# Kernel tuning notes

Hardware: AMD Instinct MI355X
Metric: run time of the kernel (lower is better)

The kernel has to match this reference:

```python
import math
import jax, jax.numpy as jnp
from jax import lax

D_MODEL = 1024
BATCH = 32
SEQ = 256
DEPTH = 2
DEC_BATCH = 8
DEC_SEQ = 4096

GRID_W = 64
N_EVEN = (DEPTH + 1) // 2
N_ODD = DEPTH // 2
EPS = 1e-6
A_WIDTH = D_MODEL // 2
A_HEADS = 4
A_DK = A_WIDTH // A_HEADS
A_DV = A_WIDTH // A_HEADS
CHUNK = 64
B_WIDTH = D_MODEL // 2
S5_GROUP = 16
S5_GROUPS = B_WIDTH // S5_GROUP
S5_P = 64
C_WIDTH = D_MODEL
CONV_W = 3
EVEN_IN = 5 * A_WIDTH + 2 * B_WIDTH
EVEN_SPLITS = (A_WIDTH, 2 * A_WIDTH, 3 * A_WIDTH, 4 * A_WIDTH, 5 * A_WIDTH, 5 * A_WIDTH + B_WIDTH)
ODD_IN = 4 * C_WIDTH


F32 = jnp.float32


def _rmsnorm(x, g):
    xf = x.astype(F32)
    y = xf * lax.rsqrt(jnp.mean(xf * xf, axis=-1, keepdims=True) + EPS) * g.astype(F32)
    return y.astype(x.dtype)


def _adaln(cvec, w, b):
    m = jnp.dot(jax.nn.silu(cvec.astype(F32)), w.astype(F32)) + b.astype(F32)
    return jnp.split(m, 3, axis=-1)


def _modulate(h, shift, scale):
    return (h.astype(F32) * (1.0 + scale[:, None, :]) + shift[:, None, :]).astype(h.dtype)


def _hgrn2_chunk_scan(q, k, v, logf, s0):
    bsz, L, H, _ = q.shape
    n = L // CHUNK

    def to_chunks(t):
        return t.reshape(bsz, n, CHUNK, H, t.shape[-1]).transpose(1, 0, 3, 2, 4)

    mask = jnp.tril(jnp.ones((CHUNK, CHUNK), dtype=bool))[:, :, None]

    def step(S, inp):
        qc, kc, vc, gc = inp
        b = jnp.cumsum(gc, axis=2)
        diff = b[:, :, :, None, :] - b[:, :, None, :, :]
        decay = jnp.exp(jnp.where(mask, diff, -jnp.inf))
        scores = jnp.einsum('bhtk,bhtsk,bhsk->bhts', qc, decay, kc)
        o = (jnp.einsum('bhts,bhsv->bhtv', scores, vc)
             + jnp.einsum('bhtk,bhkv->bhtv', qc * jnp.exp(b), S))
        b_last = b[:, :, -1:, :]
        S_new = (jnp.exp(b_last[:, :, 0, :])[..., None] * S
                 + jnp.einsum('bhsk,bhsv->bhkv', kc * jnp.exp(b_last - b), vc))
        return S_new, o

    S_fin, o = lax.scan(step, s0, (to_chunks(q), to_chunks(k), to_chunks(v), to_chunks(logf)))
    o = o.transpose(1, 0, 3, 2, 4).reshape(bsz, L, H, v.shape[-1])
    return o, S_fin


def _hgrn2_dir(q, f_pre, v, lb, s0):
    f = lb + (1.0 - lb) * jax.nn.sigmoid(f_pre)
    heads = lambda t: t.reshape(t.shape[0], t.shape[1], A_HEADS, -1)
    return _hgrn2_chunk_scan(heads(q), heads(1.0 - f), heads(v), heads(jnp.log(f)), s0)


def _complex_affine_combine(e1, e2):
    a1r, a1i, b1r, b1i = e1
    a2r, a2i, b2r, b2i = e2
    return (a2r * a1r - a2i * a1i,
            a2r * a1i + a2i * a1r,
            a2r * b1r - a2i * b1i + b2r,
            a2r * b1i + a2i * b1r + b2i)


def _s5_mixer(u, lam_re, lam_im, log_dt, b_re, b_im, c_re, c_im, d_skip, w_glu, b_glu, x0_re, x0_im):
    bsz, L, _ = u.shape
    uf = u.reshape(bsz, L, S5_GROUPS, S5_GROUP)
    dt = jnp.exp(log_dt)[..., None]
    mag = jnp.exp(lam_re * dt)
    lbar_re = mag * jnp.cos(lam_im * dt)
    lbar_im = mag * jnp.sin(lam_im * dt)
    den = lam_re * lam_re + lam_im * lam_im
    coef_re = ((lbar_re - 1.0) * lam_re + lbar_im * lam_im) / den
    coef_im = (lbar_im * lam_re - (lbar_re - 1.0) * lam_im) / den
    bb_re = coef_re[..., None] * b_re - coef_im[..., None] * b_im
    bb_im = coef_re[..., None] * b_im + coef_im[..., None] * b_re

    def one_dir(d, useq):
        lr, li = lbar_re[d], lbar_im[d]
        xr0, xi0 = x0_re[:, d], x0_im[:, d]
        bu_re = jnp.einsum('blgs,gps->blgp', useq, bb_re[d])
        bu_im = jnp.einsum('blgs,gps->blgp', useq, bb_im[d])
        bu_re = bu_re.at[:, 0].add(lr * xr0 - li * xi0)
        bu_im = bu_im.at[:, 0].add(lr * xi0 + li * xr0)
        a_re = jnp.broadcast_to(lr, bu_re.shape)
        a_im = jnp.broadcast_to(li, bu_im.shape)
        _, _, xr, xi = lax.associative_scan(_complex_affine_combine, (a_re, a_im, bu_re, bu_im), axis=1)
        y = jnp.einsum('blgp,gsp->blgs', xr, c_re[d]) - jnp.einsum('blgp,gsp->blgs', xi, c_im[d])
        return y, xr[:, -1], xi[:, -1]

    y_f, xr_f, xi_f = one_dir(0, uf)
    y_b, xr_b, xi_b = one_dir(1, uf[:, ::-1])
    y = y_f + y_b[:, ::-1] + d_skip.reshape(S5_GROUPS, S5_GROUP) * uf
    y = jax.nn.gelu(y.reshape(bsz, L, B_WIDTH))
    y = y * jax.nn.sigmoid(jnp.dot(y, w_glu) + b_glu)
    return y, jnp.stack([xr_f, xr_b], axis=1), jnp.stack([xi_f, xi_b], axis=1)


def _even_mixer(h, w_in, w_out, lb, hgrn_g, lam_re, lam_im, log_dt, b_re, b_im, c_re, c_im,
                d_skip, w_glu, b_glu, s_hgrn, s_re, s_im):
    bsz, L, _ = h.shape
    z = jnp.dot(h, w_in).astype(F32)
    q, f_fw, f_bw, v, g_a, u, g_b = jnp.split(z, EVEN_SPLITS, axis=-1)
    s_hgrn = s_hgrn.astype(F32)
    o_f, s_f = _hgrn2_dir(q, f_fw, v, lb, s_hgrn[:, 0])
    o_b, s_b = _hgrn2_dir(q[:, ::-1], f_bw[:, ::-1], v[:, ::-1], lb, s_hgrn[:, 1])
    o = o_f + o_b[:, ::-1]
    o = o * lax.rsqrt(jnp.mean(o * o, axis=-1, keepdims=True) + EPS) * hgrn_g.astype(F32).reshape(A_HEADS, A_DV)
    o_a = o.reshape(bsz, L, A_WIDTH) * jax.nn.silu(g_a)
    y_b, n_re, n_im = _s5_mixer(u, lam_re.astype(F32), lam_im.astype(F32), log_dt.astype(F32),
                                b_re.astype(F32), b_im.astype(F32), c_re.astype(F32), c_im.astype(F32),
                                d_skip.astype(F32), w_glu.astype(F32), b_glu.astype(F32),
                                s_re.astype(F32), s_im.astype(F32))
    o_b2 = y_b * jax.nn.silu(g_b)
    out = jnp.dot(jnp.concatenate([o_a, o_b2], axis=-1).astype(h.dtype), w_out)
    return out, jnp.stack([s_f, s_b], axis=1), n_re, n_im


def _row_conv(z, w, b, rows):
    bsz, L, ch = z.shape
    zr = z.reshape(bsz * rows, L // rows, ch)
    zp = jnp.pad(zr, ((0, 0), (1, 1), (0, 0)))
    out = w[0] * zp[:, :-2] + w[1] * zp[:, 1:-1] + w[2] * zp[:, 2:] + b
    return out.reshape(bsz, L, ch)


def _odd_mixer(h, w_in, w_out, conv_w, conv_b, rows):
    z = jnp.dot(h, w_in).astype(F32)
    bg, cg, v, g = jnp.split(z, 4, axis=-1)
    y = bg * _row_conv(cg * v, conv_w.astype(F32), conv_b.astype(F32), rows)
    return jnp.dot((y * jax.nn.silu(g)).astype(h.dtype), w_out)


def setup_inputs(seed: int = 0) -> dict:
    key = jax.random.key(seed)
    ks = jax.random.split(key, 32)
    D = D_MODEL
    nrm = lambda k, shape, s: jax.random.normal(k, shape, F32) * s
    G, P, S = S5_GROUPS, S5_P, S5_GROUP
    n_idx = jnp.arange(P, dtype=F32)
    return {
        "x_prompt": nrm(ks[0], (BATCH, SEQ, D), 1.0),
        "x_sample": nrm(ks[1], (DEC_BATCH, DEC_SEQ, D), 1.0),
        "state_hgrn": nrm(ks[2], (DEC_BATCH, N_EVEN, 2, A_HEADS, A_DK, A_DV), 0.5),
        "state_s5_re": nrm(ks[3], (DEC_BATCH, N_EVEN, 2, G, P), 0.1),
        "state_s5_im": nrm(ks[4], (DEC_BATCH, N_EVEN, 2, G, P), 0.1),
        "c": nrm(ks[5], (DEC_BATCH, D), 1.0),
        "c_ctx": nrm(ks[6], (D,), 1.0),
        "norm_g": 1.0 + nrm(ks[7], (DEPTH, D), 0.05),
        "w_mod": nrm(ks[8], (DEPTH, D, 3 * D), 0.5 * D ** -0.5),
        "b_mod": nrm(ks[9], (DEPTH, 3 * D), 0.02),
        "w_in_even": nrm(ks[10], (N_EVEN, D, EVEN_IN), D ** -0.5),
        "w_out_even": nrm(ks[11], (N_EVEN, A_WIDTH + B_WIDTH, D), (A_WIDTH + B_WIDTH) ** -0.5),
        "lb_logits": nrm(ks[12], (N_EVEN + 1, A_WIDTH), 0.5),
        "hgrn_norm_g": 1.0 + nrm(ks[13], (N_EVEN, A_WIDTH), 0.05),
        "s5_lam_re": -0.5 + nrm(ks[14], (N_EVEN, 2, G, P), 0.01),
        "s5_lam_im": jnp.pi * n_idx + nrm(ks[15], (N_EVEN, 2, G, P), 0.01),
        "s5_log_dt": jax.random.uniform(ks[16], (N_EVEN, 2, G), F32, math.log(1e-3), math.log(1e-1)),
        "s5_b_re": nrm(ks[17], (N_EVEN, 2, G, P, S), (2 * S) ** -0.5),
        "s5_b_im": nrm(ks[18], (N_EVEN, 2, G, P, S), (2 * S) ** -0.5),
        "s5_c_re": nrm(ks[19], (N_EVEN, 2, G, S, P), P ** -0.5),
        "s5_c_im": nrm(ks[20], (N_EVEN, 2, G, S, P), P ** -0.5),
        "s5_d": nrm(ks[21], (N_EVEN, B_WIDTH), 1.0),
        "w_glu": nrm(ks[22], (N_EVEN, B_WIDTH, B_WIDTH), B_WIDTH ** -0.5),
        "b_glu": nrm(ks[23], (N_EVEN, B_WIDTH), 0.02),
        "w_in_odd": nrm(ks[24], (N_ODD, D, ODD_IN), D ** -0.5),
        "w_out_odd": nrm(ks[25], (N_ODD, C_WIDTH, D), C_WIDTH ** -0.5),
        "conv_w": nrm(ks[26], (N_ODD, CONV_W, C_WIDTH), CONV_W ** -0.5),
        "conv_b": nrm(ks[27], (N_ODD, C_WIDTH), 0.02),
        "final_norm_g": 1.0 + nrm(ks[28], (D,), 0.05),
    }


def reference(x_prompt, x_sample, state_hgrn, state_s5_re, state_s5_im, c, c_ctx, norm_g, w_mod, b_mod,
              w_in_even, w_out_even, lb_logits, hgrn_norm_g, s5_lam_re, s5_lam_im, s5_log_dt,
              s5_b_re, s5_b_im, s5_c_re, s5_c_im, s5_d, w_glu, b_glu, w_in_odd, w_out_odd,
              conv_w, conv_b, final_norm_g):
    rows = x_sample.shape[1] // GRID_W
    n_ctx = x_prompt.shape[0]
    lb_all = jnp.cumsum(jax.nn.softmax(lb_logits.astype(F32), axis=0), axis=0)
    zero_hgrn = jnp.zeros((n_ctx, 2, A_HEADS, A_DK, A_DV), F32)
    zero_s5 = jnp.zeros((n_ctx, 2, S5_GROUPS, S5_P), F32)
    yp, ys = x_prompt, x_sample
    st_hgrn, st_re, st_im = [], [], []
    for l in range(DEPTH):
# ... rest of the reference not shown
```

## Files before the change

### kernel.hip

```cpp
#include <hip/hip_runtime.h>
#include <hip/hip_cooperative_groups.h>
#include <cstdio>
#include <cstdint>
namespace cg = cooperative_groups;
#ifndef MK_COOP
#define MK_COOP 1
#endif

namespace pg8 {
#define PG8_LAS __attribute__((address_space(3)))
typedef unsigned short bf16_t;
typedef short bf16x8 __attribute__((ext_vector_type(8)));
typedef float f32x4 __attribute__((ext_vector_type(4)));
typedef unsigned u32x4 __attribute__((ext_vector_type(4)));
constexpr int BM = 256, BK = 64, HALF = 128, HTB = HALF * BK * 2  , STAGE_BYTES = 8 * HTB, NXCD = 8, WGM = 8;

__host__ __device__ __forceinline__ int lds_byte(int r, int c) { const int st = (r >> 4) * 2 + (c >> 5), rr = r & 15, cc = c & 31, ob = rr * 64 + cc * 2; return st * 1024 + (ob ^ (((ob >> 9) & 1) << 5)); }
__host__ __device__ __forceinline__ void stage_rc(int b, int& R, int& C) { const int st = b / 1024, sb = b % 1024, swz = sb ^ (((sb >> 9) & 1) << 5); R = (st >> 1) * 16 + swz / 64; C = (st & 1) * 32 + (swz % 64) / 2; }
__host__ __device__ __forceinline__ int perm32(int rho) { const int n = rho >> 4, i = rho & 15; return 8 * (i >> 2) + 4 * n + (i & 3); }

struct Unit { int pm, pn; };
struct Gemm { const bf16_t* A; const bf16_t* Bt; int M, N, K; };

struct StaticOrder {
// ... 102 lines not shown
#undef PG8_STAGE
#undef PG8_LDA
#undef PG8_LDB
#undef PG8_MMA
#undef PG8_WAIT_V
#undef PG8_WAIT_L
#undef PG8_BAR
#undef PG8_SCHED
}
}


#define LAS __attribute__((address_space(3)))
typedef unsigned short bf16_t;
typedef short bf16x8 __attribute__((ext_vector_type(8)));
typedef short s16x4 __attribute__((ext_vector_type(4)));
typedef float f32x4 __attribute__((ext_vector_type(4)));
typedef float f32x16 __attribute__((ext_vector_type(16)));
typedef unsigned u32x4 __attribute__((ext_vector_type(4)));
typedef unsigned u32x2 __attribute__((ext_vector_type(2)));

constexpr int D = 1024, MP = 8192, MS = 32768, M = 40960, NZ = 3584;
constexpr int ZQ = 0, ZF = 512, ZV = 1536, ZGA = 2048, ZU = 2560, ZGB = 3072;
constexpr float EPS = 1e-6f;
constexpr size_t MiB = 1u << 20;
constexpr size_t WS_MOD = 1 * MiB;
constexpr size_t WS_BSEG = 1 * MiB + 512 * 1024;
constexpr size_t WS_WIN_E = 2 * MiB;
constexpr size_t WS_WOUT_E = 10 * MiB;
constexpr size_t WS_WGLU = 12 * MiB;
constexpr size_t WS_WIN_O = 13 * MiB;
constexpr size_t WS_WOUT_O = 21 * MiB;
constexpr size_t WS_XLOC = 23 * MiB;
constexpr size_t WS_H = 32 * MiB;
constexpr size_t WS_Z = 112 * MiB;
constexpr size_t WS_A2 = 392 * MiB;
constexpr size_t WS_YBF = 472 * MiB;
constexpr size_t WS_END = 512 * MiB;
constexpr size_t OUT_YS = (size_t)MP * D, OUT_SH = (size_t)M * D, OUT_SRE = OUT_SH + 32 * 2 * 4 * 128 * 128, OUT_SIM = OUT_SRE + 32 * 2 * 32 * 64;

struct Params { const float* in[29]; float* out; unsigned char* ws; int ph_lo, ph_hi, li, pad; };
enum { I_XP = 0, I_XS, I_SH, I_SRE, I_SIM, I_C, I_CCTX, I_NORMG, I_WMOD, I_BMOD, I_WINE, I_WOUTE, I_LB, I_HG, I_LRE, I_LIM, I_LDT, I_BRE, I_BIM, I_CRE, I_CIM, I_S5D, I_WGLU, I_BGLU, I_WINO, I_WOUTO, I_CW, I_CB, I_FNG };

__device__ __forceinline__ float bf2f(unsigned x) { return __uint_as_float(x << 16); }
__device__ __forceinline__ float bflo(unsigned w) { return __uint_as_float(w << 16); }
__device__ __forceinline__ float bfhi(unsigned w) { return __uint_as_float(w & 0xffff0000u); }
typedef __bf16 bf16v2 __attribute__((ext_vector_type(2)));
__device__ __forceinline__ unsigned pk2(float lo, float hi) { bf16v2 v; v[0] = (__bf16)lo; v[1] = (__bf16)hi; return __builtin_bit_cast(unsigned, v); }
__device__ __forceinline__ float fsigmoid(float x) { return __builtin_amdgcn_rcpf(1.0f + __expf(-x)); }
__device__ __forceinline__ float fsilu(float x) { return x * fsigmoid(x); }
__device__ __forceinline__ float wave_sum(float v) {
#pragma unroll
    for (int o = 1; o < 64; o <<= 1) v += __shfl_xor(v, o);
    return v;
}
__device__ __forceinline__ void unpack8(const u32x4 w, float (&f)[8]) {
    f[0] = bflo(w.x); f[1] = bfhi(w.x); f[2] = bflo(w.y); f[3] = bfhi(w.y); f[4] = bflo(w.z); f[5] = bfhi(w.z); f[6] = bflo(w.w); f[7] = bfhi(w.w);
}
__device__ __forceinline__ u32x4 pack8(const float (&f)[8]) { u32x4 w; w.x = pk2(f[0], f[1]); w.y = pk2(f[2], f[3]); w.z = pk2(f[4], f[5]); w.w = pk2(f[6], f[7]); return w; }
#define LDS_WAIT() asm volatile("s_waitcnt lgkmcnt(0)" ::: "memory")

using pg8::Unit; using pg8::HALF; using pg8::BM;
struct EpiZ {
    static constexpr bool PERM = true, AFTER_DRAIN = false;
    bf16_t* Z; const float* lbl;
    __device__ __forceinline__ void operator()(const f32x4 (&acc)[2][2][4][2], const Unit& u, int wr, int wc, int fr, int fq) const {
// ... 23 lines not shown
                    *(u32x4*)(rowp + bj * HALF) = pack8(v); } }
    }
};
struct EpiGlu {
    static constexpr bool PERM = true, AFTER_DRAIN = false;
    const bf16_t* Y; const bf16_t* Z; const float* bglu; bf16_t* A2;
    __device__ __forceinline__ void operator()(const f32x4 (&acc)[2][2][4][2], const Unit& u, int wr, int wc, int fr, int fq) const {
        const int row0 = u.pm * BM + wr * 64 + fr, col0 = u.pn * BM + wc * 32 + 8 * fq;
        float bv[2][8];
#pragma unroll
        for (int bj = 0; bj < 2; ++bj)
#pragma unroll
            for (int e = 0; e < 8; ++e) bv[bj][e] = bglu[col0 + bj * HALF + e];
#pragma unroll
        for (int ai = 0; ai < 2; ++ai) {
            u32x4 yv[4][2], zv[4][2];
#pragma unroll
            for (int m = 0; m < 4; ++m) { const size_t row = (size_t)(row0 + ai * HALF + m * 16);
#pragma unroll
                for (int bj = 0; bj < 2; ++bj) { const int col = col0 + bj * HALF; yv[m][bj] = *(const u32x4*)(Y + row * 512 + col); zv[m][bj] = *(const u32x4*)(Z + row * NZ + ZGB + col); } }
            asm volatile("" ::: "memory");
#pragma unroll
            for (int m = 0; m < 4; ++m) { const size_t row = (size_t)(row0 + ai * HALF + m * 16);
#pragma unroll
                for (int bj = 0; bj < 2; ++bj) { const int col = col0 + bj * HALF; float y[8], sg[8], o[8];
                    unpack8(yv[m][bj], y); unpack8(zv[m][bj], sg);
#pragma unroll
                    for (int e = 0; e < 8; ++e) { const float a = (e < 4 ? acc[ai][bj][m][0][e] : acc[ai][bj][m][1][e - 4]) + bv[bj][e]; o[e] = y[e] * fsigmoid(a) * sg[e]; }
                    *(u32x4*)(A2 + row * 1024 + 512 + col) = pack8(o); } }
            asm volatile("" ::: "memory");
        }
    }
};
struct EpiRes {
    static constexpr bool PERM = false, AFTER_DRAIN = false;
    const float* base_p; const float* base_s; const float* gate; float* out;
    __device__ __forceinline__ void operator()(const f32x4 (&acc)[2][2][4][2], const Unit& u, int wr, int wc, int fr, int fq) const {
        const int rowt = u.pm * BM, row0 = rowt + wr * 64 + fr, col0 = u.pn * BM + wc * 32 + 4 * fq;
        const int n = rowt < MP ? 0 : 1 + ((rowt - MP) >> 12);
        const float* base = rowt < MP ? base_p : base_s - (size_t)MP * D;
        f32x4 gv[2][2];
#pragma unroll
        for (int bj = 0; bj < 2; ++bj)
#pragma unroll
            for (int nn = 0; nn < 2; ++nn) gv[bj][nn] = *(const f32x4*)(gate + n * 3072 + col0 + bj * HALF + nn * 16);
#pragma unroll
        for (int ai = 0; ai < 2; ++ai) {
            f32x4 bv[4][2][2];
#pragma unroll
            for (int m = 0; m < 4; ++m) { const size_t off = (size_t)(row0 + ai * HALF + m * 16) * D + col0;
#pragma unroll
                for (int bj = 0; bj < 2; ++bj)
#pragma unroll
                    for (int nn = 0; nn < 2; ++nn) bv[m][bj][nn] = *(const f32x4*)(base + off + bj * HALF + nn * 16); }
            asm volatile("" ::: "memory");
#pragma unroll
            for (int m = 0; m < 4; ++m) { const size_t off = (size_t)(row0 + ai * HALF + m * 16) * D + col0;
#pragma unroll
                for (int bj = 0; bj < 2; ++bj)
#pragma unroll
                    for (int nn = 0; nn < 2; ++nn) *(f32x4*)(out + off + bj * HALF + nn * 16) = bv[m][bj][nn] + gv[bj][nn] * acc[ai][bj][m][nn]; }
            asm volatile("" ::: "memory");
        }
    }
};
struct EpiOdd {
    static constexpr bool PERM = false, AFTER_DRAIN = false;
    bf16_t* PB; bf16_t* GB;
    __device__ __forceinline__ void operator()(const f32x4 (&acc)[2][2][4][2], const Unit& u, int wr, int wc, int fr, int fq) const {
        const int row0 = u.pm * BM + wr * 64 + fr, ch0 = u.pn * 64 + 16 * wc + 4 * fq;
#pragma unroll
        for (int ai = 0; ai < 2; ++ai)
#pragma unroll
            for (int m = 0; m < 4; ++m) { const size_t off = (size_t)(row0 + ai * HALF + m * 16) * D + ch0;
                const f32x4 bg = acc[ai][0][m][0], cgv = acc[ai][0][m][1], vv = acc[ai][1][m][0], gg = acc[ai][1][m][1];
                const f32x4 p = cgv * vv; f32x4 g;
#pragma unroll
                for (int e = 0; e < 4; ++e) g[e] = bg[e] * fsilu(gg[e]);
                u32x2 wp, wg; wp.x = pk2(p[0], p[1]); wp.y = pk2(p[2], p[3]); wg.x = pk2(g[0], g[1]); wg.y = pk2(g[2], g[3]);
                *(u32x2*)(PB + off) = wp; *(u32x2*)(GB + off) = wg; }
    }
};

template <int MODE>
__device__ __forceinline__ void transpose_item(const float* W, int K, int N, bf16_t* WT, LAS float* scr, int item, int lane) {
    const int nblk = N / 32, kb = item / nblk, nb = item % nblk, k0 = 64 * kb, n0 = 32 * nb;
#pragma unroll 8
    for (int i = 0; i < 32; ++i) { const int kk = 2 * i + (lane >> 5); scr[kk * 33 + (lane & 31)] = W[(size_t)(k0 + kk) * N + n0 + (lane & 31)]; }
    LDS_WAIT();
    const int c = lane & 7;
#pragma unroll
    for (int j = 0; j < 4; ++j) { const int n = (lane >> 3) + 8 * j; const LAS float* s = scr + (8 * c) * 33 + n;
        u32x4 o; o.x = pk2(s[0 * 33], s[1 * 33]); o.y = pk2(s[2 * 33], s[3 * 33]); o.z = pk2(s[4 * 33], s[5 * 33]); o.w = pk2(s[6 * 33], s[7 * 33]);
        int dn = n0 + n;
        if (MODE == 1) { const int blk = dn >> 10, rem = dn & 1023, tile = rem >> 6, ch = rem & 63; dn = tile * 256 + 128 * (blk >> 1) + 32 * (ch >> 4) + 16 * (blk & 1) + (ch & 15); }
        *(u32x4*)(WT + (size_t)dn * K + k0 + 8 * c) = o; }
    LDS_WAIT();
}
__device__ __forceinline__ void phase0(const Params& P, LAS unsigned char* lds) {
    const int tid = threadIdx.x, lane = tid & 63, wave = tid >> 6;
    float* MOD = (float*)(P.ws + WS_MOD);
    if (blockIdx.x < 96) {
        LAS float* sc = (LAS float*)lds;
        LAS float* red = (LAS float*)(lds + 36864);
        for (int i = tid; i < 9 * 1024; i += 512) { const int n = i >> 10, k = i & 1023; const float c = n == 0 ? P.in[I_CCTX][k] : P.in[I_C][(n - 1) * 1024 + k]; sc[i] = fsilu(c); }
        __syncthreads();
        for (int item = blockIdx.x; item < 96; item += gridDim.x) {
            const int l = item / 48, jb = item % 48;
            const float* W = P.in[I_WMOD] + (size_t)l * 1024 * 3072 + jb * 64 + lane;
            float acc[9];
#pragma unroll
            for (int n = 0; n < 9; ++n) acc[n] = 0.f;
            for (int kk = 0; kk < 128; kk += 4) { const int k = wave * 128 + kk;
                const float w0 = W[(size_t)k * 3072], w1 = W[(size_t)(k + 1) * 3072], w2 = W[(size_t)(k + 2) * 3072], w3 = W[(size_t)(k + 3) * 3072];
#pragma unroll
                for (int n = 0; n < 9; ++n) { const f32x4 s = *(const LAS f32x4*)(sc + n * 1024 + k); acc[n] += s[0] * w0 + s[1] * w1 + s[2] * w2 + s[3] * w3; } }
#pragma unroll
            for (int n = 0; n < 9; ++n) red[(wave * 9 + n) * 64 + lane] = acc[n];
            __syncthreads();
            for (int i = tid; i < 576; i += 512) { const int n = i >> 6, jj = i & 63; float s = 0.f;
#pragma unroll
                for (int w = 0; w < 8; ++w) s += red[(w * 9 + n) * 64 + jj];
                MOD[(l * 9 + n) * 3072 + jb * 64 + jj] = s + P.in[I_BMOD][l * 3072 + jb * 64 + jj]; }
            __syncthreads();
        }
    }
    __syncthreads();
    LAS float* scr = (LAS float*)(lds + wave * 8448);
    const int gw = blockIdx.x * 8 + wave, NGW = gridDim.x * 8;
    constexpr int I1 = 16 * 112, I2 = 16 * 32, I3 = 8 * 16, I4 = 16 * 128, I5 = 16 * 32;
    for (int it = gw; it < I1 + I2 + I3 + I4 + I5; it += NGW) {
        int r = it;
        if (r < I1) { transpose_item<0>(P.in[I_WINE], 1024, 3584, (bf16_t*)(P.ws + WS_WIN_E), scr, r, lane); continue; } r -= I1;
        if (r < I2) { transpose_item<0>(P.in[I_WOUTE], 1024, 1024, (bf16_t*)(P.ws + WS_WOUT_E), scr, r, lane); continue; } r -= I2;
        if (r < I3) { transpose_item<0>(P.in[I_WGLU], 512, 512, (bf16_t*)(P.ws + WS_WGLU), scr, r, lane); continue; } r -= I3;
        if (r < I4) { transpose_item<1>(P.in[I_WINO], 1024, 4096, (bf16_t*)(P.ws + WS_WIN_O), scr, r, lane); continue; } r -= I4;
        transpose_item<0>(P.in[I_WOUTO], 1024, 1024, (bf16_t*)(P.ws + WS_WOUT_O), scr, r, lane);
    }
}

__device__ __forceinline__ void phase_norm(const float* xp, const float* xs, const float* ng, const float* mod, bf16_t* H) {
    const int lane = threadIdx.x & 63, gw = blockIdx.x * 8 + (threadIdx.x >> 6), NGW = gridDim.x * 8;
    for (int m = gw; m < M; m += NGW) {
        const float* xr = m < MP ? xp + (size_t)m * D : xs + (size_t)(m - MP) * D; const int n = m < MP ? 0 : 1 + ((m - MP) >> 12);
        f32x4 v[4]; float ss = 0.f;
#pragma unroll
        for (int j = 0; j < 4; ++j) { v[j] = *(const f32x4*)(xr + 4 * lane + 256 * j); ss += (v[j][0] * v[j][0] + v[j][1] * v[j][1]) + (v[j][2] * v[j][2] + v[j][3] * v[j][3]); }
        const float rstd = rsqrtf(wave_sum(ss) * (1.0f / D) + EPS);
#pragma unroll
        for (int j = 0; j < 4; ++j) { const int col = 4 * lane + 256 * j;
            const f32x4 g = *(const f32x4*)(ng + col), sh = *(const f32x4*)(mod + n * 3072 + col), sc = *(const f32x4*)(mod + n * 3072 + 1024 + col);
            const f32x4 y = v[j] * rstd * g * (sc + 1.0f) + sh;
            u32x2 w; w.x = pk2(y[0], y[1]); w.y = pk2(y[2], y[3]); *(u32x2*)(H + (size_t)m * D + col) = w; }
    }
}
__device__ __forceinline__ void phase_final_norm(float* out, const float* g) {
    const int lane = threadIdx.x & 63, gw = blockIdx.x * 8 + (threadIdx.x >> 6), NGW = gridDim.x * 8;
    for (int m = gw; m < M; m += NGW) { float* xr = out + (size_t)m * D;
// ... 91 lines not shown
            for (int vi = 0; vi < 4; ++vi) { const int vt = 4 * (w & 1) + vi; f32x4 ao = (f32x4){0.f, 0.f, 0.f, 0.f};
#pragma unroll
                for (int ks = 0; ks < 2; ++ks) { const bf16x8 a = *(const LAS bf16x8*)(lds + HG_VT + (16 * vt + col) * HG_SP + ks * 64 + quad * 16);
                    const bf16x8 b = *(const LAS bf16x8*)(lds + HG_P + (16 * tt + col) * HG_SP + ks * 64 + quad * 16); ao = MFMA16(a, b, ao); }
#pragma unroll
                for (int ks = 0; ks < 4; ++ks) { const bf16x8 a = *(const LAS bf16x8*)(lds + HG_ST + (16 * vt + col) * HG_QP + ks * 64 + quad * 16);
                    const bf16x8 b = *(const LAS bf16x8*)(lds + HG_Q + (16 * tt + col) * HG_QP + ks * 64 + quad * 16); ao = MFMA16(a, b, ao); }
                const int pos = 64 * c + 16 * tt + col; const int row = rowbase + (d ? 255 - pos : pos);
                u32x2 ow; ow.x = pk2(ao[0], ao[1]); ow.y = pk2(ao[2], ao[3]);
                *(u32x2*)(OB + (size_t)row * 512 + 128 * h + 16 * vt + 4 * quad) = ow; }
        }
#pragma unroll
        for (int vt = 0; vt < 8; ++vt) {
#pragma unroll
            for (int ks = 0; ks < 2; ++ks) { const bf16x8 a = *(const LAS bf16x8*)(lds + HG_KT + (16 * w + col) * HG_SP + ks * 64 + quad * 16);
                const bf16x8 b = *(const LAS bf16x8*)(lds + HG_VT + (16 * vt + col) * HG_SP + ks * 64 + quad * 16); S[vt] = MFMA16(a, b, S[vt]); }
            S[vt] = S[vt] * e2v; }
    }
#undef HG_LOAD
    if (!PASS2) {
#pragma unroll
        for (int vt = 0; vt < 8; ++vt)
#pragma unroll
            for (int j = 0; j < 4; ++j) SLOC[(size_t)slot * 16384 + (16 * w + 4 * quad + j) * 128 + 16 * vt + col] = S[vt][j];
        if (qt == 0) BSEG[slot * 128 + ch] = bsum;
    } else if (sg < 32) {
        float* o = P.out + OUT_SH + (size_t)((sg * 2 + d) * 4 + h) * 16384;
#pragma unroll
        for (int vt = 0; vt < 8; ++vt)
#pragma unroll
            for (int j = 0; j < 4; ++j) o[(16 * w + 4 * quad + j) * 128 + 16 * vt + col] = S[vt][j];
    }
    __syncthreads();
}
__device__ __forceinline__ void hgrn_carry(const Params& P) {
    float* SLOC = (float*)(P.ws + WS_A2); const float* BSEG = (const float*)(P.ws + WS_BSEG);
    const int gt = blockIdx.x * 512 + threadIdx.x, NT = gridDim.x * 512;
    for (int idx = gt; idx < 64 * 16384; idx += NT) { const int chain = idx >> 14, e = idx & 16383, b = chain >> 3, h = (chain >> 1) & 3, d = chain & 1, k = e >> 7;
        float run = P.in[I_SH][(size_t)((b * 2 + d) * 4 + h) * 16384 + e];
        for (int jj = 0; jj < 16; ++jj) { const int ks = d ? 15 - jj : jj; const int slot = ((b * 16 + ks) << 3) | (h << 1) | d;
            const float tmp = SLOC[(size_t)slot * 16384 + e]; SLOC[(size_t)slot * 16384 + e] = run; run = __expf(BSEG[slot * 128 + k]) * run + tmp; } }
}

template <bool PASS2>
__device__ __forceinline__ void s5_task(const Params& P, LAS unsigned char* img, int task) {
    const int lane = threadIdx.x & 63, n = lane & 31, hh = lane >> 5;
    const int d = task & 1, g = (task >> 1) & 31, pr = task >> 6;
    const int segA = PASS2 ? 2 * pr : 32 + 2 * pr, myseg = segA + hh;
    const bf16_t* Z = (const bf16_t*)(P.ws + WS_Z);
    float* XLOC = (float*)(P.ws + WS_XLOC);
    const int dg = d * 32 + g;
    const float dt = __expf(P.in[I_LDT][dg]);
    float lr[2], li[2], xr[2], xi[2]; bf16x8 Bf[4], Cf[4][2];
    float cre[2], cim[2];
#pragma unroll
    for (int pp = 0; pp < 2; ++pp) { const int p = 32 * pp + n; const float lre = P.in[I_LRE][dg * 64 + p], lim = P.in[I_LIM][dg * 64 + p];
        const float mag = expf(lre * dt); float sn, cs; sincosf(lim * dt, &sn, &cs); lr[pp] = mag * cs; li[pp] = mag * sn;
        const float den = lre * lre + lim * lim; cre[pp] = ((lr[pp] - 1.0f) * lre + li[pp] * lim) / den; cim[pp] = (li[pp] * lre - (lr[pp] - 1.0f) * lim) / den; }
#pragma unroll
    for (int jt = 0; jt < 4; ++jt) { const int pp = jt & 1, part = jt >> 1, p = 32 * pp + n; float v[8];
        const float* br = P.in[I_BRE] + (size_t)(dg * 64 + p) * 16 + 8 * hh; const float* bi = P.in[I_BIM] + (size_t)(dg * 64 + p) * 16 + 8 * hh;
#pragma unroll
        for (int j = 0; j < 8; ++j) v[j] = part ? (cre[pp] * bi[j] + cim[pp] * br[j]) : (cre[pp] * br[j] - cim[pp] * bi[j]);
        Bf[jt] = __builtin_bit_cast(bf16x8, pack8(v)); }
    if (PASS2) {
#pragma unroll
// ... 180 lines not shown
        if (old + 1u == (gen + 1u) * nloc) {
            __builtin_amdgcn_fence(__ATOMIC_RELEASE, "agent");
            asm volatile("s_waitcnt vmcnt(0)" ::: "memory");
            const unsigned og = xb_add(&bar[XB_TOP], 1u);
            const unsigned tg = og / nx;
            if (og + 1u == (tg + 1u) * nx) xb_add(&bar[XB_TOPGEN], 1u);
            else XB_SPIN(xb_ld(&bar[XB_TOPGEN]) == tg, bar);
            __builtin_amdgcn_fence(__ATOMIC_ACQUIRE, "agent");
            xb_add(&bar[XB_XGEN(b.x)], 1u);
            asm volatile("s_waitcnt vmcnt(0)" ::: "memory");
        } else {
            XB_SPIN(xb_ld(&bar[XB_XGEN(b.x)]) == gen, bar);
            __builtin_amdgcn_fence(__ATOMIC_ACQUIRE, "agent");
            asm volatile("s_waitcnt vmcnt(0)" ::: "memory");
        }
    }
    __syncthreads();
}


constexpr int LDS_BYTES = 133120;
constexpr int NPHASE = 14;
__global__ void __launch_bounds__(512, 2) mk_fwd(Params P) {
    extern __shared__ __attribute__((aligned(16))) unsigned char lds_raw[];
    LAS unsigned char* lds = (LAS unsigned char*)lds_raw;
    cg::grid_group grid = cg::this_grid();
    const int lo = P.ph_lo, hi = P.ph_hi;
    if (threadIdx.x < 4) ((LAS unsigned*)(lds + 131072))[threadIdx.x] = 0u;
    __syncthreads();
    XcdBarrier bar = xcd_barrier_post((unsigned*)P.ws + P.li * XCD_BAR_WORDS, (volatile LAS unsigned*)(lds + 131072));
    if (hi < 0) grid.sync();
    const int wave = threadIdx.x >> 6;
    bf16_t* H = (bf16_t*)(P.ws + WS_H); bf16_t* Zb = (bf16_t*)(P.ws + WS_Z); bf16_t* A2 = (bf16_t*)(P.ws + WS_A2); bf16_t* YBF = (bf16_t*)(P.ws + WS_YBF);
    float* MOD = (float*)(P.ws + WS_MOD); float* Y1 = (float*)(P.ws + WS_Z);
#ifndef PHMASK
#define PHMASK 0x3fff
#endif
#ifndef DBLMASK
#define DBLMASK 0
#endif
#define IN(k) ((PHMASK & (1 << (k))) && lo <= (k) && (k) < hi)
#ifdef USE_CG_SYNC
#define SEAM(k) do { if (lo <= (k) && (k) + 1 < hi) grid.sync(); } while (0)
#else
#define SEAM(k) do { if (lo <= (k) && (k) + 1 < hi) xcd_barrier(bar); } while (0)
#endif
    if (IN(0)) _Pragma("nounroll") for (int rep_ = 0; rep_ < 1 + ((DBLMASK >> 0) & 1); ++rep_) phase0(P, lds);
    SEAM(0);
    if (IN(1)) _Pragma("nounroll") for (int rep_ = 0; rep_ < 1 + ((DBLMASK >> 1) & 1); ++rep_) phase_norm(P.in[I_XP], P.in[I_XS], P.in[I_NORMG], MOD, H);
    SEAM(1);
    if (IN(2)) _Pragma("nounroll") for (int rep_ = 0; rep_ < 1 + ((DBLMASK >> 2) & 1); ++rep_) { pg8::Gemm g{H, (const bf16_t*)(P.ws + WS_WIN_E), M, NZ, 1024}; pg8::StaticOrder S; S.init(M, NZ, gridDim.x, blockIdx.x);
        EpiZ E{Zb, P.in[I_LB]}; pg8::gemm_phase<EpiZ, pg8::StaticOrder>(lds, g, S, E); }
    SEAM(2);
    if (IN(3)) _Pragma("nounroll") for (int rep_ = 0; rep_ < 1 + ((DBLMASK >> 3) & 1); ++rep_) {
        _Pragma("nounroll") for (int r2_ = 0; r2_ < 1 + ((DBLMASK >> 14) & 1); ++r2_)
        for (int t = blockIdx.x; t < 1024; t += gridDim.x) hgrn_task<false>(P, lds, t);
        _Pragma("nounroll") for (int r2_ = 0; r2_ < 1 + ((DBLMASK >> 15) & 1); ++r2_)
        for (int t = blockIdx.x * 8 + wave; t < 4096; t += gridDim.x * 8) s5_task<false>(P, lds + wave * 8192, t);
    }
    SEAM(3);
    if (IN(4)) _Pragma("nounroll") for (int rep_ = 0; rep_ < 1 + ((DBLMASK >> 4) & 1); ++rep_) hgrn_carry(P);
    SEAM(4);
    if (IN(5)) _Pragma("nounroll") for (int rep_ = 0; rep_ < 1 + ((DBLMASK >> 5) & 1); ++rep_) {
        _Pragma("nounroll") for (int r2_ = 0; r2_ < 1 + ((DBLMASK >> 16) & 1); ++r2_)
        for (int t = blockIdx.x; t < 1280; t += gridDim.x) hgrn_task<true>(P, lds, t);
        _Pragma("nounroll") for (int r2_ = 0; r2_ < 1 + ((DBLMASK >> 17) & 1); ++r2_)
        for (int t = blockIdx.x * 8 + wave; t < 5120; t += gridDim.x * 8) s5_task<true>(P, lds + wave * 8192, t);
    }
    SEAM(5);
    if (IN(6)) _Pragma("nounroll") for (int rep_ = 0; rep_ < 1 + ((DBLMASK >> 6) & 1); ++rep_) phase_combine(P);
    SEAM(6);
    if (IN(7)) _Pragma("nounroll") for (int rep_ = 0; rep_ < 1 + ((DBLMASK >> 7) & 1); ++rep_) { pg8::Gemm g{YBF, (const bf16_t*)(P.ws + WS_WGLU), M, 512, 512}; pg8::StaticOrder S; S.init(M, 512, gridDim.x, blockIdx.x);
        EpiGlu E{YBF, Zb, P.in[I_BGLU], A2}; pg8::gemm_phase<EpiGlu, pg8::StaticOrder>(lds, g, S, E); }
    SEAM(7);
    if (IN(8)) _Pragma("nounroll") for (int rep_ = 0; rep_ < 1 + ((DBLMASK >> 8) & 1); ++rep_) { pg8::Gemm g{A2, (const bf16_t*)(P.ws + WS_WOUT_E), M, 1024, 1024}; pg8::StaticOrder S; S.init(M, 1024, gridDim.x, blockIdx.x);
        EpiRes E{P.in[I_XP], P.in[I_XS], MOD + 2048, Y1}; pg8::gemm_phase<EpiRes, pg8::StaticOrder>(lds, g, S, E); }
    SEAM(8);
    if (IN(9)) _Pragma("nounroll") for (int rep_ = 0; rep_ < 1 + ((DBLMASK >> 9) & 1); ++rep_) phase_norm(Y1, Y1 + (size_t)MP * D, P.in[I_NORMG] + 1024, MOD + 9 * 3072, H);
    SEAM(9);
    if (IN(10)) _Pragma("nounroll") for (int rep_ = 0; rep_ < 1 + ((DBLMASK >> 10) & 1); ++rep_) { pg8::Gemm g{H, (const bf16_t*)(P.ws + WS_WIN_O), M, 4096, 1024}; pg8::StaticOrder S; S.init(M, 4096, gridDim.x, blockIdx.x);
        EpiOdd E{(bf16_t*)(P.ws + WS_Z + 160 * MiB), A2}; pg8::gemm_phase<EpiOdd, pg8::StaticOrder>(lds, g, S, E); }
    SEAM(10);
    if (IN(11)) _Pragma("nounroll") for (int rep_ = 0; rep_ < 1 + ((DBLMASK >> 11) & 1); ++rep_) phase_conv(P);
    SEAM(11);
    if (IN(12)) _Pragma("nounroll") for (int rep_ = 0; rep_ < 1 + ((DBLMASK >> 12) & 1); ++rep_) { pg8::Gemm g{H, (const bf16_t*)(P.ws + WS_WOUT_O), M, 1024, 1024}; pg8::StaticOrder S; S.init(M, 1024, gridDim.x, blockIdx.x);
        EpiRes E{Y1, Y1 + (size_t)MP * D, MOD + 9 * 3072 + 2048, P.out}; pg8::gemm_phase<EpiRes, pg8::StaticOrder>(lds, g, S, E); }
    SEAM(12);
#ifdef PROBE_SYNCS
    for (int i_ = 0; i_ < PROBE_SYNCS; ++i_) xcd_barrier(bar);
#endif
    if (IN(13)) _Pragma("nounroll") for (int rep_ = 0; rep_ < 1 + ((DBLMASK >> 13) & 1); ++rep_) phase_final_norm(P.out, P.in[I_FNG]);
#undef IN
#undef SEAM
}

extern "C" void kernel_launch(void* const* d_in, const int* in_sizes, int n_in, void* d_out, int out_size, void* d_ws, size_t ws_size, hipStream_t stream) {
    static int grid = 0;
    if (grid == 0) {
        if (n_in != 29 || ws_size < WS_END) { fprintf(stderr, "kernel_launch: unexpected n_in %d / ws_size %zu (need %zu)\n", n_in, ws_size, (size_t)WS_END); grid = -1; return; }
        int dev = 0, cus = 0, per_cu = 0;
        hipGetDevice(&dev); hipDeviceGetAttribute(&cus, hipDeviceAttributeMultiprocessorCount, dev);
        if (hipFuncSetAttribute((const void*)mk_fwd, hipFuncAttributeMaxDynamicSharedMemorySize, LDS_BYTES) != hipSuccess) { fprintf(stderr, "kernel_launch: hipFuncSetAttribute failed\n"); grid = -1; return; }
        if (hipOccupancyMaxActiveBlocksPerMultiprocessor(&per_cu, (const void*)mk_fwd, 512, LDS_BYTES) != hipSuccess || per_cu < 1) { fprintf(stderr, "kernel_launch: occupancy query says %d\n", per_cu); per_cu = 1; }
        (void)hipGetLastError();
        grid = cus * per_cu;
        fprintf(stderr, "kernel_launch: grid %d (cus %d x %d)\n", grid, cus, per_cu);
    }
    if (grid < 0) return;
    Params p{};
    (void)hipMemsetAsync(d_ws, 0, 65536, stream);
    for (int i = 0; i < 29; ++i) p.in[i] = (const float*)d_in[i];
    p.out = (float*)d_out; p.ws = (unsigned char*)d_ws;
#if MK_COOP
    void* args[] = {&p};
#ifdef PROBE_SPLIT
    p.ph_lo = 0; p.ph_hi = PROBE_SPLIT + 1;
    (void)hipLaunchCooperativeKernel((const void*)mk_fwd, dim3(grid), dim3(512), args, LDS_BYTES, stream);
    p.ph_lo = PROBE_SPLIT; p.ph_hi = NPHASE; p.li = 1;
#else
// ... 9 lines not shown
```

Before: 1.743 ms.

## Fuse odd-layer pre-norm into residual epilogue and defer rstd to odd GEMM

The residual epilogue of the even-layer output GEMM now writes the new residual stream as bf16, writes an unnormalized modulated input H scaled by norm gain and (1+scale), and emits per-row partial sums of squares. A light phase reduces these partials to per-row rstd. The odd input GEMM epilogue applies rstd and a precomputed shift@W_in bias (computed as a small gemv during an earlier phase), replacing the full separate RMSNorm pass. The residual is now stored in bf16 instead of fp32, which lowers memory traffic but adds rounding error. The modulation gemv is also refactored into a shared helper.

```diff
diff --git a/kernel.hip b/kernel.hip
--- a/kernel.hip
+++ b/kernel.hip
@@ -158,6 +158,9 @@
 constexpr size_t WS_WIN_O = 13 * MiB;
 constexpr size_t WS_WOUT_O = 21 * MiB;
 constexpr size_t WS_XLOC = 23 * MiB;
+constexpr size_t WS_SSP = 27 * MiB;
+constexpr size_t WS_RSTD = 30 * MiB;
+constexpr size_t WS_SW = 31 * MiB;
 constexpr size_t WS_H = 32 * MiB;
 constexpr size_t WS_Z = 112 * MiB;
 constexpr size_t WS_A2 = 392 * MiB;
@@ -247,48 +250,96 @@
         }
     }
 };
-struct EpiRes {
+struct EpiRes3 {
     static constexpr bool PERM = false, AFTER_DRAIN = false;
-    const float* base_p; const float* base_s; const float* gate; float* out;
+    const float* xp; const float* xs; const float* mod0; const float* mod1; const float* ng1; bf16_t* Y1b; bf16_t* H; float* SSP;
     __device__ __forceinline__ void operator()(const f32x4 (&acc)[2][2][4][2], const Unit& u, int wr, int wc, int fr, int fq) const {
         const int rowt = u.pm * BM, row0 = rowt + wr * 64 + fr, col0 = u.pn * BM + wc * 32 + 4 * fq;
         const int n = rowt < MP ? 0 : 1 + ((rowt - MP) >> 12);
-        const float* base = rowt < MP ? base_p : base_s - (size_t)MP * D;
+        const float* base = rowt < MP ? xp : xs - (size_t)MP * D;
+        f32x4 gv[2][2], gm[2][2];
+#pragma unroll
+        for (int bj = 0; bj < 2; ++bj)
+#pragma unroll
+            for (int nn = 0; nn < 2; ++nn) { const int c = col0 + bj * HALF + nn * 16; gv[bj][nn] = *(const f32x4*)(mod0 + n * 3072 + 2048 + c);
+                gm[bj][nn] = *(const f32x4*)(ng1 + c) * (*(const f32x4*)(mod1 + n * 3072 + 1024 + c) + 1.0f); }
+#pragma unroll
+        for (int ai = 0; ai < 2; ++ai)
+#pragma unroll
+            for (int mp = 0; mp < 2; ++mp) {
+                f32x4 bv[2][2][2];
+#pragma unroll
+                for (int mm = 0; mm < 2; ++mm) { const size_t off = (size_t)(row0 + ai * HALF + (2 * mp + mm) * 16) * D + col0;
+#pragma unroll
+                    for (int bj = 0; bj < 2; ++bj)
+#pragma unroll
+                        for (int nn = 0; nn < 2; ++nn) bv[mm][bj][nn] = *(const f32x4*)(base + off + bj * HALF + nn * 16); }
+                asm volatile("" ::: "memory");
+#pragma unroll
+                for (int mm = 0; mm < 2; ++mm) { const int m = 2 * mp + mm; const int row = row0 + ai * HALF + m * 16; const size_t off = (size_t)row * D + col0; float ss = 0.f;
+#pragma unroll
+                    for (int bj = 0; bj < 2; ++bj)
+#pragma unroll
+                        for (int nn = 0; nn < 2; ++nn) { const f32x4 y = bv[mm][bj][nn] + gv[bj][nn] * acc[ai][bj][m][nn]; const f32x4 hh = y * gm[bj][nn];
+                            ss += (y[0] * y[0] + y[1] * y[1]) + (y[2] * y[2] + y[3] * y[3]);
+                            u32x2 wy, wh; wy.x = pk2(y[0], y[1]); wy.y = pk2(y[2], y[3]); wh.x = pk2(hh[0], hh[1]); wh.y = pk2(hh[2], hh[3]);
+                            *(u32x2*)(Y1b + off + bj * HALF + nn * 16) = wy; *(u32x2*)(H + off + bj * HALF + nn * 16) = wh; }
+                    ss += __shfl_xor(ss, 16); ss += __shfl_xor(ss, 32);
+                    if (fq == 0) SSP[((size_t)row * 4 + u.pn) * 4 + wc] = ss; }
+                asm volatile("" ::: "memory");
+            }
+    }
+};
+struct EpiRes5 {
+    static constexpr bool PERM = false, AFTER_DRAIN = false;
+    const bf16_t* Y1b; const float* mod1; float* out;
+    __device__ __forceinline__ void operator()(const f32x4 (&acc)[2][2][4][2], const Unit& u, int wr, int wc, int fr, int fq) const {
+        const int rowt = u.pm * BM, row0 = rowt + wr * 64 + fr, col0 = u.pn * BM + wc * 32 + 4 * fq;
+        const int n = rowt < MP ? 0 : 1 + ((rowt - MP) >> 12);
         f32x4 gv[2][2];
 #pragma unroll
         for (int bj = 0; bj < 2; ++bj)
 #pragma unroll
-            for (int nn = 0; nn < 2; ++nn) gv[bj][nn] = *(const f32x4*)(gate + n * 3072 + col0 + bj * HALF + nn * 16);
+            for (int nn = 0; nn < 2; ++nn) gv[bj][nn] = *(const f32x4*)(mod1 + n * 3072 + 2048 + col0 + bj * HALF + nn * 16);
 #pragma unroll
         for (int ai = 0; ai < 2; ++ai) {
-            f32x4 bv[4][2][2];
+            u32x2 bv[4][2][2];
 #pragma unroll
             for (int m = 0; m < 4; ++m) { const size_t off = (size_t)(row0 + ai * HALF + m * 16) * D + col0;
 #pragma unroll
                 for (int bj = 0; bj < 2; ++bj)
 #pragma unroll
-                    for (int nn = 0; nn < 2; ++nn) bv[m][bj][nn] = *(const f32x4*)(base + off + bj * HALF + nn * 16); }
+                    for (int nn = 0; nn < 2; ++nn) bv[m][bj][nn] = *(const u32x2*)(Y1b + off + bj * HALF + nn * 16); }
             asm volatile("" ::: "memory");
 #pragma unroll
             for (int m = 0; m < 4; ++m) { const size_t off = (size_t)(row0 + ai * HALF + m * 16) * D + col0;
 #pragma unroll
                 for (int bj = 0; bj < 2; ++bj)
 #pragma unroll
-                    for (int nn = 0; nn < 2; ++nn) *(f32x4*)(out + off + bj * HALF + nn * 16) = bv[m][bj][nn] + gv[bj][nn] * acc[ai][bj][m][nn]; }
+                    for (int nn = 0; nn < 2; ++nn) { const u32x2 w = bv[m][bj][nn]; const f32x4 b = (f32x4){bflo(w.x), bfhi(w.x), bflo(w.y), bfhi(w.y)};
+                        *(f32x4*)(out + off + bj * HALF + nn * 16) = b + gv[bj][nn] * acc[ai][bj][m][nn]; } }
             asm volatile("" ::: "memory");
         }
     }
 };
 struct EpiOdd {
     static constexpr bool PERM = false, AFTER_DRAIN = false;
-    bf16_t* PB; bf16_t* GB;
+    bf16_t* PB; bf16_t* GB; const float* RSTD; const float* SW;
     __device__ __forceinline__ void operator()(const f32x4 (&acc)[2][2][4][2], const Unit& u, int wr, int wc, int fr, int fq) const {
-        const int row0 = u.pm * BM + wr * 64 + fr, ch0 = u.pn * 64 + 16 * wc + 4 * fq;
+        const int rowt = u.pm * BM, row0 = rowt + wr * 64 + fr, ch0 = u.pn * 64 + 16 * wc + 4 * fq;
+        const int n = rowt < MP ? 0 : 1 + ((rowt - MP) >> 12);
+        f32x4 sw[4]; float rs[2][4];
+#pragma unroll
+        for (int blk = 0; blk < 4; ++blk) sw[blk] = *(const f32x4*)(SW + n * 4096 + blk * 1024 + ch0);
 #pragma unroll
         for (int ai = 0; ai < 2; ++ai)
 #pragma unroll
-            for (int m = 0; m < 4; ++m) { const size_t off = (size_t)(row0 + ai * HALF + m * 16) * D + ch0;
-                const f32x4 bg = acc[ai][0][m][0], cgv = acc[ai][0][m][1], vv = acc[ai][1][m][0], gg = acc[ai][1][m][1];
+            for (int m = 0; m < 4; ++m) rs[ai][m] = RSTD[row0 + ai * HALF + m * 16];
+#pragma unroll
+        for (int ai = 0; ai < 2; ++ai)
+#pragma unroll
+            for (int m = 0; m < 4; ++m) { const size_t off = (size_t)(row0 + ai * HALF + m * 16) * D + ch0; const float r = rs[ai][m];
+                const f32x4 bg = acc[ai][0][m][0] * r + sw[0], cgv = acc[ai][0][m][1] * r + sw[1], vv = acc[ai][1][m][0] * r + sw[2], gg = acc[ai][1][m][1] * r + sw[3];
                 const f32x4 p = cgv * vv; f32x4 g;
 #pragma unroll
                 for (int e = 0; e < 4; ++e) g[e] = bg[e] * fsilu(gg[e]);
@@ -312,33 +363,35 @@
         *(u32x4*)(WT + (size_t)dn * K + k0 + 8 * c) = o; }
     LDS_WAIT();
 }
+__device__ __forceinline__ void gemv9_item(LAS unsigned char* lds, const float* W, int ldw, int jb, const float* bias, float* out, int ldo) {
+    const int tid = threadIdx.x, lane = tid & 63, wave = tid >> 6;
+    const LAS float* sc = (const LAS float*)lds; LAS float* red = (LAS float*)(lds + 36864);
+    const float* Wc = W + jb * 64 + lane;
+    float acc[9];
+#pragma unroll
+    for (int n = 0; n < 9; ++n) acc[n] = 0.f;
+    for (int kk = 0; kk < 128; kk += 4) { const int k = wave * 128 + kk;
+        const float w0 = Wc[(size_t)k * ldw], w1 = Wc[(size_t)(k + 1) * ldw], w2 = Wc[(size_t)(k + 2) * ldw], w3 = Wc[(size_t)(k + 3) * ldw];
+#pragma unroll
+        for (int n = 0; n < 9; ++n) { const f32x4 sv = *(const LAS f32x4*)(sc + n * 1024 + k); acc[n] += sv[0] * w0 + sv[1] * w1 + sv[2] * w2 + sv[3] * w3; } }
+#pragma unroll
+    for (int n = 0; n < 9; ++n) red[(wave * 9 + n) * 64 + lane] = acc[n];
+    __syncthreads();
+    for (int i = tid; i < 576; i += 512) { const int n = i >> 6, jj = i & 63; float sum = 0.f;
+#pragma unroll
+        for (int w = 0; w < 8; ++w) sum += red[(w * 9 + n) * 64 + jj];
+        out[n * ldo + jb * 64 + jj] = sum + (bias ? bias[jb * 64 + jj] : 0.f); }
+    __syncthreads();
+}
 __device__ __forceinline__ void phase0(const Params& P, LAS unsigned char* lds) {
     const int tid = threadIdx.x, lane = tid & 63, wave = tid >> 6;
     float* MOD = (float*)(P.ws + WS_MOD);
     if (blockIdx.x < 96) {
         LAS float* sc = (LAS float*)lds;
-        LAS float* red = (LAS float*)(lds + 36864);
         for (int i = tid; i < 9 * 1024; i += 512) { const int n = i >> 10, k = i & 1023; const float c = n == 0 ? P.in[I_CCTX][k] : P.in[I_C][(n - 1) * 1024 + k]; sc[i] = fsilu(c); }
         __syncthreads();
-        for (int item = blockIdx.x; item < 96; item += gridDim.x) {
-            const int l = item / 48, jb = item % 48;
-            const float* W = P.in[I_WMOD] + (size_t)l * 1024 * 3072 + jb * 64 + lane;
-            float acc[9];
-#pragma unroll
-            for (int n = 0; n < 9; ++n) acc[n] = 0.f;
-            for (int kk = 0; kk < 128; kk += 4) { const int k = wave * 128 + kk;
-                const float w0 = W[(size_t)k * 3072], w1 = W[(size_t)(k + 1) * 3072], w2 = W[(size_t)(k + 2) * 3072], w3 = W[(size_t)(k + 3) * 3072];
-#pragma unroll
-                for (int n = 0; n < 9; ++n) { const f32x4 s = *(const LAS f32x4*)(sc + n * 1024 + k); acc[n] += s[0] * w0 + s[1] * w1 + s[2] * w2 + s[3] * w3; } }
-#pragma unroll
-            for (int n = 0; n < 9; ++n) red[(wave * 9 + n) * 64 + lane] = acc[n];
-            __syncthreads();
-            for (int i = tid; i < 576; i += 512) { const int n = i >> 6, jj = i & 63; float s = 0.f;
-#pragma unroll
-                for (int w = 0; w < 8; ++w) s += red[(w * 9 + n) * 64 + jj];
-                MOD[(l * 9 + n) * 3072 + jb * 64 + jj] = s + P.in[I_BMOD][l * 3072 + jb * 64 + jj]; }
-            __syncthreads();
-        }
+        for (int item = blockIdx.x; item < 96; item += gridDim.x) { const int l = item / 48, jb = item % 48;
+            gemv9_item(lds, P.in[I_WMOD] + (size_t)l * 1024 * 3072, 3072, jb, P.in[I_BMOD] + l * 3072, MOD + l * 9 * 3072, 3072); }
     }
     __syncthreads();
     LAS float* scr = (LAS float*)(lds + wave * 8448);
@@ -496,6 +549,20 @@
             for (int j = 0; j < 4; ++j) o[(16 * w + 4 * quad + j) * 128 + 16 * vt + col] = S[vt][j];
     }
     __syncthreads();
+}
+__device__ __forceinline__ void sw_items(const Params& P, LAS unsigned char* lds) {
+    if (blockIdx.x < 64) { LAS float* sc = (LAS float*)lds; const float* mod1 = (const float*)(P.ws + WS_MOD) + 9 * 3072;
+        for (int i = threadIdx.x; i < 9 * 1024; i += 512) sc[i] = mod1[(i >> 10) * 3072 + (i & 1023)];
+        __syncthreads();
+        for (int item = blockIdx.x; item < 64; item += gridDim.x) gemv9_item(lds, P.in[I_WINO], 4096, item, nullptr, (float*)(P.ws + WS_SW), 4096);
+    }
+}
+__device__ __forceinline__ void phase_rstd(const Params& P) {
+    const float* SSP = (const float*)(P.ws + WS_SSP); float* RSTD = (float*)(P.ws + WS_RSTD);
+    for (int row = blockIdx.x * 512 + threadIdx.x; row < M; row += gridDim.x * 512) { const f32x4* p = (const f32x4*)(SSP + (size_t)row * 16);
+        const f32x4 a = p[0], b = p[1], c = p[2], d = p[3];
+        const float ss = ((a[0] + a[1]) + (a[2] + a[3])) + ((b[0] + b[1]) + (b[2] + b[3])) + ((c[0] + c[1]) + (c[2] + c[3])) + ((d[0] + d[1]) + (d[2] + d[3]));
+        RSTD[row] = rsqrtf(ss * (1.0f / D) + EPS); }
 }
 __device__ __forceinline__ void hgrn_carry(const Params& P) {
     float* SLOC = (float*)(P.ws + WS_A2); const float* BSEG = (const float*)(P.ws + WS_BSEG);
@@ -742,7 +809,7 @@
     if (hi < 0) grid.sync();
     const int wave = threadIdx.x >> 6;
     bf16_t* H = (bf16_t*)(P.ws + WS_H); bf16_t* Zb = (bf16_t*)(P.ws + WS_Z); bf16_t* A2 = (bf16_t*)(P.ws + WS_A2); bf16_t* YBF = (bf16_t*)(P.ws + WS_YBF);
-    float* MOD = (float*)(P.ws + WS_MOD); float* Y1 = (float*)(P.ws + WS_Z);
+    float* MOD = (float*)(P.ws + WS_MOD); bf16_t* Y1b = (bf16_t*)(P.ws + WS_Z);
 #ifndef PHMASK
 #define PHMASK 0x3fff
 #endif
@@ -769,7 +836,7 @@
         for (int t = blockIdx.x * 8 + wave; t < 4096; t += gridDim.x * 8) s5_task<false>(P, lds + wave * 8192, t);
     }
     SEAM(3);
-    if (IN(4)) _Pragma("nounroll") for (int rep_ = 0; rep_ < 1 + ((DBLMASK >> 4) & 1); ++rep_) hgrn_carry(P);
+    if (IN(4)) _Pragma("nounroll") for (int rep_ = 0; rep_ < 1 + ((DBLMASK >> 4) & 1); ++rep_) { sw_items(P, lds); hgrn_carry(P); }
     SEAM(4);
     if (IN(5)) _Pragma("nounroll") for (int rep_ = 0; rep_ < 1 + ((DBLMASK >> 5) & 1); ++rep_) {
         _Pragma("nounroll") for (int r2_ = 0; r2_ < 1 + ((DBLMASK >> 16) & 1); ++r2_)
@@ -784,17 +851,17 @@
         EpiGlu E{YBF, Zb, P.in[I_BGLU], A2}; pg8::gemm_phase<EpiGlu, pg8::StaticOrder>(lds, g, S, E); }
     SEAM(7);
     if (IN(8)) _Pragma("nounroll") for (int rep_ = 0; rep_ < 1 + ((DBLMASK >> 8) & 1); ++rep_) { pg8::Gemm g{A2, (const bf16_t*)(P.ws + WS_WOUT_E), M, 1024, 1024}; pg8::StaticOrder S; S.init(M, 1024, gridDim.x, blockIdx.x);
-        EpiRes E{P.in[I_XP], P.in[I_XS], MOD + 2048, Y1}; pg8::gemm_phase<EpiRes, pg8::StaticOrder>(lds, g, S, E); }
+        EpiRes3 E{P.in[I_XP], P.in[I_XS], MOD, MOD + 9 * 3072, P.in[I_NORMG] + 1024, Y1b, H, (float*)(P.ws + WS_SSP)}; pg8::gemm_phase<EpiRes3, pg8::StaticOrder>(lds, g, S, E); }
     SEAM(8);
-    if (IN(9)) _Pragma("nounroll") for (int rep_ = 0; rep_ < 1 + ((DBLMASK >> 9) & 1); ++rep_) phase_norm(Y1, Y1 + (size_t)MP * D, P.in[I_NORMG] + 1024, MOD + 9 * 3072, H);
+    if (IN(9)) _Pragma("nounroll") for (int rep_ = 0; rep_ < 1 + ((DBLMASK >> 9) & 1); ++rep_) phase_rstd(P);
     SEAM(9);
     if (IN(10)) _Pragma("nounroll") for (int rep_ = 0; rep_ < 1 + ((DBLMASK >> 10) & 1); ++rep_) { pg8::Gemm g{H, (const bf16_t*)(P.ws + WS_WIN_O), M, 4096, 1024}; pg8::StaticOrder S; S.init(M, 4096, gridDim.x, blockIdx.x);
-        EpiOdd E{(bf16_t*)(P.ws + WS_Z + 160 * MiB), A2}; pg8::gemm_phase<EpiOdd, pg8::StaticOrder>(lds, g, S, E); }
+        EpiOdd E{(bf16_t*)(P.ws + WS_Z + 160 * MiB), A2, (const float*)(P.ws + WS_RSTD), (const float*)(P.ws + WS_SW)}; pg8::gemm_phase<EpiOdd, pg8::StaticOrder>(lds, g, S, E); }
     SEAM(10);
     if (IN(11)) _Pragma("nounroll") for (int rep_ = 0; rep_ < 1 + ((DBLMASK >> 11) & 1); ++rep_) phase_conv(P);
     SEAM(11);
     if (IN(12)) _Pragma("nounroll") for (int rep_ = 0; rep_ < 1 + ((DBLMASK >> 12) & 1); ++rep_) { pg8::Gemm g{H, (const bf16_t*)(P.ws + WS_WOUT_O), M, 1024, 1024}; pg8::StaticOrder S; S.init(M, 1024, gridDim.x, blockIdx.x);
-        EpiRes E{Y1, Y1 + (size_t)MP * D, MOD + 9 * 3072 + 2048, P.out}; pg8::gemm_phase<EpiRes, pg8::StaticOrder>(lds, g, S, E); }
+        EpiRes5 E{Y1b, MOD + 9 * 3072, P.out}; pg8::gemm_phase<EpiRes5, pg8::StaticOrder>(lds, g, S, E); }
     SEAM(12);
 #ifdef PROBE_SYNCS
     for (int i_ = 0; i_ < PROBE_SYNCS; ++i_) xcd_barrier(bar);
```

Result: no change. 1.716 ms (-1.5%).
